# Kernel optimization log

Measured on AMD Instinct MI355X. Metric: run time of the kernel, lower is better.

## Reference

```python
"""Four-layer hybrid decoder trunk (Griffin-style parallel gated merge).

Each layer:
  h = RMSNorm(x)
  z = h @ W_in  -> [q | k | v (3 dilation groups x 8 heads x 64) | ssm input (512) | gate_attn (D) | gate_ssm (D)]
  A = dilated causal sliding-window attention (LongNet mixture of dilations, QK-norm, NoPE),
      groups combined per head slot by their softmax denominators, projected 512 -> D
  S = S5 complex-diagonal SSM (32 groups of 16 channels, 64 complex states each, ZOH),
      Re(C x) + D u, GELU, GLU whose two projections map 512 -> D
  x = x + (sigmoid(gate_attn) * A + sigmoid(gate_ssm) * S) @ W_out
  x = x + SwiGLU(RMSNorm(x))
Input x: (BATCH, SEQ, D_MODEL) float32; output: (BATCH, SEQ, D_MODEL).
"""
import math
import jax, jax.numpy as jnp
from jax import lax


D_MODEL = 1024
BATCH = 2
SEQ = 8192
DEPTH = 4

HEAD_DIM = 64
HEADS_PER_GROUP = D_MODEL // 2 // HEAD_DIM
ATTN_PATTERN = ((128, 1), (512, 4), (2048, 16))
N_ATTN_GROUPS = len(ATTN_PATTERN)
ATTN_WIDTH = HEADS_PER_GROUP * HEAD_DIM
QKV_GROUP_WIDTH = N_ATTN_GROUPS * ATTN_WIDTH
BLK = 128
SSM_WIDTH = D_MODEL // 2
SSM_GROUP = 16
SSM_GROUPS = SSM_WIDTH // SSM_GROUP
SSM_STATE = 64
DT_MIN = 1e-3
DT_MAX = 1e-1
D_FF = ((8 * D_MODEL + 3 * 256 - 1) // (3 * 256)) * 256
EPS = 1e-6
IN_COLS = 3 * QKV_GROUP_WIDTH + SSM_WIDTH + 2 * D_MODEL
SPLIT_POINTS = (QKV_GROUP_WIDTH, 2 * QKV_GROUP_WIDTH, 3 * QKV_GROUP_WIDTH,
                3 * QKV_GROUP_WIDTH + SSM_WIDTH, 3 * QKV_GROUP_WIDTH + SSM_WIDTH + D_MODEL)


def rms_norm(t, gain):
    t32 = t.astype(jnp.float32)
    y = t32 * lax.rsqrt(jnp.mean(t32 * t32, axis=-1, keepdims=True) + EPS) * gain.astype(jnp.float32)
    return y.astype(t.dtype)


def head_rms_norm(t, gain):
    t32 = t.astype(jnp.float32)
    return t32 * lax.rsqrt(jnp.mean(t32 * t32, axis=-1, keepdims=True) + EPS) * gain.astype(jnp.float32)


def dilated_window_attention(q, k, v, window, dilation):
    """Causal attention of position t to t, t-d, t-2d, ..., t-(window//d)*d.
    q, k, v: (B, L, H, E) float32. Returns o (B, L, H, E) and log-denominator (B, L, H).
    Positions are split into d residue classes (strided gather); within each class the
    pattern is a causal band of span window//d, evaluated on 128-query blocks against
    the previous + current key block."""
    b_, L, H, E = q.shape
    span = window // dilation
    unit = dilation * BLK
    Lp = -(-L // unit) * unit
    M = Lp // dilation
    nb = M // BLK

    def to_blocks(t):
        t = jnp.pad(t, ((0, 0), (0, Lp - L), (0, 0), (0, 0)))
        t = t.reshape(b_, M, dilation, H, E).transpose(0, 2, 3, 1, 4)
        return t.reshape(b_, dilation, H, nb, BLK, E)

    def with_prev(t):
        prev = jnp.pad(t[:, :, :, :-1], ((0, 0), (0, 0), (0, 0), (1, 0), (0, 0), (0, 0)))
        return jnp.concatenate([prev, t], axis=4)

    qb = to_blocks(q)
    kw = with_prev(to_blocks(k))
    vw = with_prev(to_blocks(v))
    s = jnp.einsum('brhnqe,brhnke->brhnqk', qb, kw) * (HEAD_DIM ** -0.5)
    qi = jnp.arange(BLK)[:, None]
    ki = jnp.arange(2 * BLK)[None, :]
    dist = BLK + qi - ki
    blk = jnp.arange(nb)[:, None, None]
    mask = (dist >= 0) & (dist <= span) & (blk * BLK + ki - BLK >= 0)
    s = jnp.where(mask, s, -jnp.inf)
    m = jnp.max(s, axis=-1, keepdims=True)
    p = jnp.exp(s - m)
    denom = jnp.sum(p, axis=-1, keepdims=True)
    o = jnp.einsum('brhnqk,brhnke->brhnqe', p, vw) / denom
    lse = (m + jnp.log(denom))[..., 0]
    o = o.reshape(b_, dilation, H, M, E).transpose(0, 3, 1, 2, 4).reshape(b_, Lp, H, E)[:, :L]
    lse = lse.reshape(b_, dilation, H, M).transpose(0, 3, 1, 2).reshape(b_, Lp, H)[:, :L]
    return o, lse


def dilated_attention(q, k, v, g_q, g_k):
    b_, L, _ = q.shape
    shape = (b_, L, N_ATTN_GROUPS, HEADS_PER_GROUP, HEAD_DIM)
    q = head_rms_norm(q.reshape(shape), g_q)
    k = head_rms_norm(k.reshape(shape), g_k)
    v = v.reshape(shape).astype(jnp.float32)
    outs, lses = [], []
    for gi, (window, dilation) in enumerate(ATTN_PATTERN):
        o, lse = dilated_window_attention(q[:, :, gi], k[:, :, gi], v[:, :, gi], window, dilation)
        outs.append(o)
        lses.append(lse)
    w = jax.nn.softmax(jnp.stack(lses, axis=0), axis=0)
    out = jnp.sum(w[..., None] * jnp.stack(outs, axis=0), axis=0)
    return out.reshape(b_, L, ATTN_WIDTH)


def _complex_linear_combine(e1, e2):
    a1r, a1i, b1r, b1i = e1
    a2r, a2i, b2r, b2i = e2
    ar = a2r * a1r - a2i * a1i
    ai = a2r * a1i + a2i * a1r
    br = a2r * b1r - a2i * b1i + b2r
    bi = a2r * b1i + a2i * b1r + b2i
    return (ar, ai, br, bi)


def s5_ssm(u, lam_re, lam_im, log_dt, b_re, b_im, c_re, c_im, d_skip):
    """u: (B, L, SSM_WIDTH). Groups of 16 channels drive a 64-state complex diagonal
    system (MIMO within group). ZOH: Abar = exp(L dt), Bbar = (Abar - 1)/L * B.
    Returns Re(C x_t) + D u_t, shape (B, L, SSM_WIDTH), float32."""
    b_, L, _ = u.shape
    u = u.astype(jnp.float32)
    lr = lam_re.astype(jnp.float32)
    li = lam_im.astype(jnp.float32)
    dt = jnp.exp(log_dt.astype(jnp.float32))[:, None]
    mag = jnp.exp(lr * dt)
    ang = li * dt
    abar_re = mag * jnp.cos(ang)
    abar_im = mag * jnp.sin(ang)
    nr = abar_re - 1.0
    ni = abar_im
    den = lr * lr + li * li
    cr = ((nr * lr + ni * li) / den)[..., None]
    ci = ((ni * lr - nr * li) / den)[..., None]
    br = b_re.astype(jnp.float32)
    bi = b_im.astype(jnp.float32)
    bbar_re = cr * br - ci * bi
    bbar_im = cr * bi + ci * br
    ug = u.reshape(b_, L, SSM_GROUPS, SSM_GROUP)
    bu_re = jnp.einsum('blgc,gpc->lbgp', ug, bbar_re)
    bu_im = jnp.einsum('blgc,gpc->lbgp', ug, bbar_im)
    a_re = jnp.broadcast_to(abar_re[None, None], (L, 1, SSM_GROUPS, SSM_STATE))
    a_im = jnp.broadcast_to(abar_im[None, None], (L, 1, SSM_GROUPS, SSM_STATE))
    _, _, xr, xi = lax.associative_scan(_complex_linear_combine, (a_re, a_im, bu_re, bu_im), axis=0)
    y = (jnp.einsum('lbgp,gcp->blgc', xr, c_re.astype(jnp.float32))
         - jnp.einsum('lbgp,gcp->blgc', xi, c_im.astype(jnp.float32)))
    return y.reshape(b_, L, SSM_WIDTH) + d_skip.astype(jnp.float32) * u


def setup_inputs(seed: int = 0) -> dict:
    key = jax.random.key(seed)
    ks = jax.random.split(key, 24)
    f32 = jnp.float32

    def normal(k, shape, scale):
        return jax.random.normal(k, shape, f32) * scale

    n_idx = jnp.arange(SSM_STATE, dtype=f32)
    return {
        "x": normal(ks[0], (BATCH, SEQ, D_MODEL), 1.0),
        "g_mix": 1.0 + normal(ks[1], (DEPTH, D_MODEL), 0.02),
        "w_in": normal(ks[2], (DEPTH, D_MODEL, IN_COLS), D_MODEL ** -0.5),
        "g_q": 1.0 + normal(ks[3], (DEPTH, HEAD_DIM), 0.02),
        "g_k": 1.0 + normal(ks[4], (DEPTH, HEAD_DIM), 0.02),
        "w_attn_proj": normal(ks[5], (DEPTH, ATTN_WIDTH, D_MODEL), ATTN_WIDTH ** -0.5),
        "lambda_re": -0.5 + normal(ks[6], (DEPTH, SSM_GROUPS, SSM_STATE), 0.01),
        "lambda_im": math.pi * n_idx + normal(ks[7], (DEPTH, SSM_GROUPS, SSM_STATE), 0.01),
        "log_dt": jax.random.uniform(ks[8], (DEPTH, SSM_GROUPS), f32, math.log(DT_MIN), math.log(DT_MAX)),
        "b_re": normal(ks[9], (DEPTH, SSM_GROUPS, SSM_STATE, SSM_GROUP), (2 * SSM_GROUP) ** -0.5),
        "b_im": normal(ks[10], (DEPTH, SSM_GROUPS, SSM_STATE, SSM_GROUP), (2 * SSM_GROUP) ** -0.5),
        "c_re": normal(ks[11], (DEPTH, SSM_GROUPS, SSM_GROUP, SSM_STATE), (2 * SSM_STATE) ** -0.5),
        "c_im": normal(ks[12], (DEPTH, SSM_GROUPS, SSM_GROUP, SSM_STATE), (2 * SSM_STATE) ** -0.5),
        "d_skip": normal(ks[13], (DEPTH, SSM_WIDTH), 1.0),
        "w_glu_a": normal(ks[14], (DEPTH, SSM_WIDTH, D_MODEL), SSM_WIDTH ** -0.5),
        "w_glu_b": normal(ks[15], (DEPTH, SSM_WIDTH, D_MODEL), SSM_WIDTH ** -0.5),
        "w_out": normal(ks[16], (DEPTH, D_MODEL, D_MODEL), D_MODEL ** -0.5),
        "g_ffn": 1.0 + normal(ks[17], (DEPTH, D_MODEL), 0.02),
        "w_ffn_gate": normal(ks[18], (DEPTH, D_MODEL, D_FF), D_MODEL ** -0.5),
        "w_ffn_up": normal(ks[19], (DEPTH, D_MODEL, D_FF), D_MODEL ** -0.5),
        "w_ffn_down": normal(ks[20], (DEPTH, D_FF, D_MODEL), D_FF ** -0.5),
    }


def reference(x, g_mix, w_in, g_q, g_k, w_attn_proj, lambda_re, lambda_im, log_dt,
              b_re, b_im, c_re, c_im, d_skip, w_glu_a, w_glu_b, w_out,
              g_ffn, w_ffn_gate, w_ffn_up, w_ffn_down):
    for l in range(DEPTH):
        h = rms_norm(x, g_mix[l])
        z = h @ w_in[l]
        q, k, v, u, gate_a, gate_s = jnp.split(z, SPLIT_POINTS, axis=-1)
        a = dilated_attention(q, k, v, g_q[l], g_k[l]).astype(x.dtype)
        a_out = a @ w_attn_proj[l]
        y = s5_ssm(u, lambda_re[l], lambda_im[l], log_dt[l], b_re[l], b_im[l],
                   c_re[l], c_im[l], d_skip[l])
        y = jax.nn.gelu(y).astype(x.dtype)
        s_out = (y @ w_glu_a[l]) * jax.nn.sigmoid(y @ w_glu_b[l])
        mix = jax.nn.sigmoid(gate_a) * a_out + jax.nn.sigmoid(gate_s) * s_out
        x = x + mix @ w_out[l]
        h2 = rms_norm(x, g_ffn[l])
        x = x + (jax.nn.silu(h2 @ w_ffn_gate[l]) * (h2 @ w_ffn_up[l])) @ w_ffn_down[l]
    return x
```

## Files before the change

kernel.hip:

```cpp
#include <hip/hip_runtime.h>
#include <hip/hip_cooperative_groups.h>
#include <cstdio>
#include <cstdint>
namespace cg = cooperative_groups;

#ifndef REP_MASK
#define REP_MASK 0
#endif
#ifndef REP_PH
#define REP_PH 0
#endif
#ifndef REP_ATT
#define REP_ATT 0
#endif
#ifndef SYNC_X
#define SYNC_X 1
#endif
#define NREP(k) (((REP_MASK >> (k)) & 1) ? 2 : 1)
#ifndef MK_SINGLE
#define MK_SINGLE 1
#endif

namespace pg8 {
#define PG8_LAS __attribute__((address_space(3)))
// ... 369 lines not shown
    const float* c_re = a.in[11 + zero] + (size_t)(l * 32 + g) * 1024; const float* c_im = a.in[12 + zero] + (size_t)(l * 32 + g) * 1024;
    const float ldt = a.in[8 + zero][l * 32 + g];
    const double INV_2PI = 0.15915494309189533577, TWO_PI = 6.283185307179586476925;
    float brv[2], biv[2], crv[2], civ[2], lrv[5], liv[5];
#pragma unroll
    for (int q = 0; q < 2; ++q) { const int i = tid + NTHR * q; brv[q] = b_re[i]; biv[q] = b_im[i]; crv[q] = c_re[i]; civ[q] = c_im[i]; }
#pragma unroll
    for (int q = 0; q < 5; ++q) { const int i = tid + NTHR * q, p = i & 63; lrv[q] = lam_re[p]; liv[q] = lam_im[p]; }
    const float dt = expf(ldt);
#pragma unroll
    for (int q = 0; q < 2; ++q) { const int i = tid + NTHR * q, p = i >> 4; const float lr = lam_re[p], li = lam_im[p];
        const double angle = (double)li * (double)dt; const double rr = angle - TWO_PI * rint(angle * INV_2PI);
        float sn, cs; sincosf((float)rr, &sn, &cs); const float mag = expf(lr * dt);
        const float nr = mag * cs - 1.0f, ni = mag * sn, den = lr * lr + li * li;
        const float cr = (nr * lr + ni * li) / den, ci = (ni * lr - nr * li) / den;
        bb[i * 2] = cr * brv[q] - ci * biv[q]; bb[i * 2 + 1] = cr * biv[q] + ci * brv[q];
        cc[i * 2] = crv[q]; cc[i * 2 + 1] = civ[q]; }
#pragma unroll
    for (int q = 0; q < 5; ++q) { const int i = tid + NTHR * q; if (i < 33 * 64) { const int j = i >> 6;
        const double angle = (double)liv[q] * (double)dt * (double)j; const double rr = angle - TWO_PI * rint(angle * INV_2PI);
        float sn, cs; sincosf((float)rr, &sn, &cs); const float mag = expf(lrv[q] * dt * (float)j);
        pw[i * 2] = mag * cs; pw[i * 2 + 1] = mag * sn; } }
    __syncthreads();
    bf16* KT = (bf16*)(tab + TB_KT) + (size_t)g * 32 * 256; bf16* E = (bf16*)(tab + TB_E) + (size_t)g * 128 * 512; bf16* P = (bf16*)(tab + TB_P) + (size_t)g * 512 * 128;
    float* AT = (float*)(tab + TB_AT) + g * 128;
    { const int j = tid >> 4, c = tid & 15; float acc16[16];
#pragma unroll
      for (int q = 0; q < 16; ++q) acc16[q] = 0.f;
      for (int p = 0; p < 64; ++p) { const float Cr = cc[(c * 64 + p) * 2], Ci = cc[(c * 64 + p) * 2 + 1], wr_ = pw[(j * 64 + p) * 2], wi_ = pw[(j * 64 + p) * 2 + 1];
          const float tr = Cr * wr_ - Ci * wi_, ti = Cr * wi_ + Ci * wr_; const f32x4* b4 = (const f32x4*)(bb + p * 32);
#pragma unroll
          for (int q = 0; q < 8; ++q) { const f32x4 bv = b4[q]; acc16[2 * q] += tr * bv.x - ti * bv.y; acc16[2 * q + 1] += tr * bv.z - ti * bv.w; } }
      u32x4 o0, o1; o0.x = pk2(acc16[0], acc16[1]); o0.y = pk2(acc16[2], acc16[3]); o0.z = pk2(acc16[4], acc16[5]); o0.w = pk2(acc16[6], acc16[7]);
      o1.x = pk2(acc16[8], acc16[9]); o1.y = pk2(acc16[10], acc16[11]); o1.z = pk2(acc16[12], acc16[13]); o1.w = pk2(acc16[14], acc16[15]);
      *(u32x4*)(KT + (size_t)tid * 16) = o0; *(u32x4*)(KT + (size_t)tid * 16 + 8) = o1; }
    for (int i8 = tid; i8 < 128 * 64; i8 += NTHR) { const int row = i8 >> 6, k8 = i8 & 63, p = row & 63, s_ = k8 >> 1, c0 = (k8 & 1) * 8, j = 31 - s_;
        const float wr_ = pw[(j * 64 + p) * 2], wi_ = pw[(j * 64 + p) * 2 + 1]; const f32x4* b4 = (const f32x4*)(bb + (p * 16 + c0) * 2); float v[8];
#pragma unroll
        for (int q = 0; q < 4; ++q) { const f32x4 bv = b4[q];
            v[2 * q] = (row < 64) ? (wr_ * bv.x - wi_ * bv.y) : (wr_ * bv.y + wi_ * bv.x); v[2 * q + 1] = (row < 64) ? (wr_ * bv.z - wi_ * bv.w) : (wr_ * bv.w + wi_ * bv.z); }
        u32x4 o; o.x = pk2(v[0], v[1]); o.y = pk2(v[2], v[3]); o.z = pk2(v[4], v[5]); o.w = pk2(v[6], v[7]);
        *(u32x4*)(E + (size_t)i8 * 8) = o; }
    for (int i8 = tid; i8 < 512 * 16; i8 += NTHR) { const int row = i8 >> 4, q0 = (i8 & 15) * 8, p0 = q0 & 63, t = row >> 4, c = row & 15, j = t + 1;
        const f32x4* c4 = (const f32x4*)(cc + (c * 64 + p0) * 2); const f32x4* w4 = (const f32x4*)(pw + (j * 64 + p0) * 2); float v[8];
#pragma unroll
        for (int q = 0; q < 4; ++q) { const f32x4 cv = c4[q], wv = w4[q];
            v[2 * q] = (q0 < 64) ? (cv.x * wv.x - cv.y * wv.y) : -(cv.x * wv.y + cv.y * wv.x); v[2 * q + 1] = (q0 < 64) ? (cv.z * wv.z - cv.w * wv.w) : -(cv.z * wv.w + cv.w * wv.z); }
        u32x4 o; o.x = pk2(v[0], v[1]); o.y = pk2(v[2], v[3]); o.z = pk2(v[4], v[5]); o.w = pk2(v[6], v[7]);
        *(u32x4*)(P + (size_t)i8 * 8) = o; }
    if (tid < 64) { AT[tid] = pw[(32 * 64 + tid) * 2]; AT[64 + tid] = pw[(32 * 64 + tid) * 2 + 1]; }
    __syncthreads();
}

constexpr int QP = 72, VP = 272;
constexpr int LQ_OFF = 0, LK_OFF = 128 * QP * 2, LV_OFF = LK_OFF + 256 * QP * 2;
constexpr size_t QPLANE = (size_t)2 * 3 * 8 * 8192 * 64;
struct AttnItem { int gi, h, b, n; size_t qrow0; };
__device__ __forceinline__ AttnItem attn_decode(int item) {
    AttnItem A; int it = item; const int rn = it & 63; it >>= 6; A.h = it & 7; it >>= 3; A.gi = it % 3; A.b = it / 3;
    const int dsh = 2 * A.gi, nbsh = 6 - dsh; const int r = rn >> nbsh; A.n = rn & ((1 << nbsh) - 1);
    A.qrow0 = ((size_t)(A.b * 3 + A.gi) * 8 + A.h) * 8192 + (size_t)r * (8192 >> dsh) + 128 * A.n;
    return A;
}
__device__ __forceinline__ void attn_load(const AttnItem& A, const bf16* QH, int tid, u32x4 (&qv)[2], u32x4 (&kv)[4], u32x4 (&vv)[4]) {
    const bf16* qp = QH + A.qrow0 * 64 + tid * 8;
#pragma unroll
    for (int rd = 0; rd < 2; ++rd) qv[rd] = *(const u32x4*)(qp + rd * 4096);
#pragma unroll
    for (int rd = 0; rd < 4; ++rd) {
        if (A.n > 0 || rd >= 2) { const bf16* p = qp + QPLANE + (rd - 2) * 4096; kv[rd] = *(const u32x4*)p; vv[rd] = *(const u32x4*)(p + QPLANE); }
        else { kv[rd] = (u32x4){0u, 0u, 0u, 0u}; vv[rd] = (u32x4){0u, 0u, 0u, 0u}; } }
}
__device__ __forceinline__ void attn_stage(const float* gq, const float* gk, unsigned char* lds, int tid, const u32x4 (&qv)[2], const u32x4 (&kv)[4], const u32x4 (&vv)[4]) {
    asm volatile("" : "+v"(tid));
    bf16* Qs = (bf16*)(lds + LQ_OFF); bf16* Ks = (bf16*)(lds + LK_OFF); bf16* Vt = (bf16*)(lds + LV_OFF);
    const int chunk = tid & 7, rowi = tid >> 3;
    float gqv[8], gkv[8];
#pragma unroll
    for (int i = 0; i < 8; ++i) { gqv[i] = gq[chunk * 8 + i] * 0.125f; gkv[i] = gk[chunk * 8 + i]; }
#pragma unroll
    for (int rd = 0; rd < 2; ++rd) { float f[8]; f[0] = bflo(qv[rd].x); f[1] = bfhi(qv[rd].x); f[2] = bflo(qv[rd].y); f[3] = bfhi(qv[rd].y); f[4] = bflo(qv[rd].z); f[5] = bfhi(qv[rd].z); f[6] = bflo(qv[rd].w); f[7] = bfhi(qv[rd].w);
        float ss = 0.f;
#pragma unroll
        for (int i = 0; i < 8; ++i) ss += f[i] * f[i];
        ss += __shfl_xor(ss, 1); ss += __shfl_xor(ss, 2); ss += __shfl_xor(ss, 4);
        const float rs = rsqrtf(ss * (1.f / 64.f) + EPS);
        u32x4 w; w.x = pk2(f[0] * rs * gqv[0], f[1] * rs * gqv[1]); w.y = pk2(f[2] * rs * gqv[2], f[3] * rs * gqv[3]); w.z = pk2(f[4] * rs * gqv[4], f[5] * rs * gqv[5]); w.w = pk2(f[6] * rs * gqv[6], f[7] * rs * gqv[7]);
        *(u32x4*)(Qs + (rowi + 64 * rd) * QP + chunk * 8) = w; }
#pragma unroll
    for (int rd = 0; rd < 4; ++rd) { float f[8]; f[0] = bflo(kv[rd].x); f[1] = bfhi(kv[rd].x); f[2] = bflo(kv[rd].y); f[3] = bfhi(kv[rd].y); f[4] = bflo(kv[rd].z); f[5] = bfhi(kv[rd].z); f[6] = bflo(kv[rd].w); f[7] = bfhi(kv[rd].w);
        float ss = 0.f;
#pragma unroll
        for (int i = 0; i < 8; ++i) ss += f[i] * f[i];
        ss += __shfl_xor(ss, 1); ss += __shfl_xor(ss, 2); ss += __shfl_xor(ss, 4);
        const float rs = rsqrtf(ss * (1.f / 64.f) + EPS);
        u32x4 w; w.x = pk2(f[0] * rs * gkv[0], f[1] * rs * gkv[1]); w.y = pk2(f[2] * rs * gkv[2], f[3] * rs * gkv[3]); w.z = pk2(f[4] * rs * gkv[4], f[5] * rs * gkv[5]); w.w = pk2(f[6] * rs * gkv[6], f[7] * rs * gkv[7]);
        const int ki = rowi + 64 * rd;
        *(u32x4*)(Ks + ki * QP + chunk * 8) = w;
        bf16* vp = Vt + (chunk * 8) * VP + (ki ^ (chunk << 2));
        vp[0 * VP] = (bf16)(vv[rd].x & 0xffffu); vp[1 * VP] = (bf16)(vv[rd].x >> 16); vp[2 * VP] = (bf16)(vv[rd].y & 0xffffu); vp[3 * VP] = (bf16)(vv[rd].y >> 16);
        vp[4 * VP] = (bf16)(vv[rd].z & 0xffffu); vp[5 * VP] = (bf16)(vv[rd].z >> 16); vp[6 * VP] = (bf16)(vv[rd].w & 0xffffu); vp[7 * VP] = (bf16)(vv[rd].w >> 16); }
}
__device__ __forceinline__ void attn_compute(const AttnItem& A, bf16* QH, float* LSE, unsigned char* lds, int tid) {
    asm volatile("" : "+v"(tid));
    const bf16* Qs = (const bf16*)(lds + LQ_OFF); const bf16* Ks = (const bf16*)(lds + LK_OFF); const bf16* Vt = (const bf16*)(lds + LV_OFF);
    const int n = A.n;
    const int w = tid >> 6, lane = tid & 63, fr = lane & 15, fq = lane >> 4, kt0 = w & ~1;
    bf16x8 qf[2];
#pragma unroll
    for (int kk = 0; kk < 2; ++kk) qf[kk] = *(const bf16x8*)(Qs + (16 * w + fr) * QP + 32 * kk + 8 * fq);
    f32x4 s[10];
#pragma unroll
    for (int t = 0; t < 10; ++t) { s[t] = (f32x4){0.f, 0.f, 0.f, 0.f};
#pragma unroll
        for (int kk = 0; kk < 2; ++kk) { const bf16x8 kf = *(const bf16x8*)(Ks + (16 * (kt0 + t) + fr) * QP + 32 * kk + 8 * fq); s[t] = __builtin_amdgcn_mfma_f32_16x16x32_bf16(kf, qf[kk], s[t], 0, 0, 0); }
    }
    const int qi = 16 * w + fr; float mx = -INFINITY;
    const int dbase = 16 * (kt0 - w) + 4 * fq - fr, kbase = 16 * kt0 + 4 * fq - ((n > 0) ? 0 : 128);
#pragma unroll
    for (int t = 0; t < 10; ++t)
#pragma unroll
        for (int j = 0; j < 4; ++j) { const int dlt = dbase + 16 * t + j; const int bad = (dlt | (128 - dlt) | (kbase + 16 * t + j)) >> 31;
            s[t][j] += __int_as_float(bad & (int)0xff800000); mx = fmaxf(mx, s[t][j]); }
    mx = fmaxf(mx, __shfl_xor(mx, 16)); mx = fmaxf(mx, __shfl_xor(mx, 32));
    float sum = 0.f;
#pragma unroll
    for (int t = 0; t < 10; ++t)
#pragma unroll
        for (int j = 0; j < 4; ++j) { const float p = __builtin_amdgcn_exp2f((s[t][j] - mx) * 1.44269504089f); s[t][j] = p; sum += p; }
    sum += __shfl_xor(sum, 16); sum += __shfl_xor(sum, 32);
    f32x4 o[4];
#pragma unroll
    for (int dt = 0; dt < 4; ++dt) o[dt] = (f32x4){0.f, 0.f, 0.f, 0.f};
#pragma unroll
    for (int jj = 0; jj < 5; ++jj) {
        u32x4 pw; pw.x = pk2(s[2 * jj][0], s[2 * jj][1]); pw.y = pk2(s[2 * jj][2], s[2 * jj][3]); pw.z = pk2(s[2 * jj + 1][0], s[2 * jj + 1][1]); pw.w = pk2(s[2 * jj + 1][2], s[2 * jj + 1][3]);
        const bf16x8 pf = __builtin_bit_cast(bf16x8, pw);
#pragma unroll
        for (int dt = 0; dt < 4; ++dt) { const int dd = 16 * dt + fr, sw = ((dd >> 3) & 7) << 2, kb = 32 * (kt0 / 2 + jj) + 4 * fq;
            const bf16* vr = Vt + dd * VP;
            const u32x2 lo = *(const u32x2*)(vr + (kb ^ sw)), hi = *(const u32x2*)(vr + ((kb + 16) ^ sw)); u32x4 vw; vw.x = lo.x; vw.y = lo.y; vw.z = hi.x; vw.w = hi.y;
            o[dt] = __builtin_amdgcn_mfma_f32_16x16x32_bf16(__builtin_bit_cast(bf16x8, vw), pf, o[dt], 0, 0, 0); } }
    const float inv = 1.0f / sum;
    const size_t prow = A.qrow0 + qi;
    bf16* op = QH + prow * 64 + 4 * fq;
#pragma unroll
    for (int dt = 0; dt < 4; ++dt) { u32x2 w2; w2.x = pk2(o[dt][0] * inv, o[dt][1] * inv); w2.y = pk2(o[dt][2] * inv, o[dt][3] * inv); *(u32x2*)(op + 16 * dt) = w2; }
    if (fq == 0) LSE[prow] = mx + logf(sum);
}

constexpr int ULP = 520;
__device__ __forceinline__ void ssm_stage_u(const bf16* UH, int g, int mt, unsigned char* lds, int tid) {
    const bf16* src = UH + ((size_t)g * 16384 + (size_t)mt * 2048) * 16;
    u32x4 v[8];
#pragma unroll
    for (int k = 0; k < 8; ++k) v[k] = *(const u32x4*)(src + (size_t)(tid + NTHR * k) * 8);
#pragma unroll
    for (int k = 0; k < 8; ++k) { const int i = tid + NTHR * k; *(u32x4*)(lds + (i >> 6) * (ULP * 2) + (i & 63) * 16) = v[k]; }
}
__device__ __forceinline__ void ssm_s1_item(int item, const bf16* UH, unsigned char* ws, const unsigned char* tab, unsigned char* lds, int tid) {
    const int g = item >> 3, mt = item & 7, w = tid >> 6, lane = tid & 63, fr = lane & 15, fq = lane >> 4;
    const bf16* E = (const bf16*)(tab + TB_E) + (size_t)g * 128 * 512; float* S = (float*)(ws + WS_S);
    const bf16* ep = E + (size_t)(16 * w + fr) * 512 + 8 * fq;
    bf16x8 ef[16];
#pragma unroll
    for (int ks = 0; ks < 16; ++ks) ef[ks] = *(const bf16x8*)(ep + 32 * ks);
    ssm_stage_u(UH, g, mt, lds, tid);
    __syncthreads();
    const bf16* UL = (const bf16*)lds;
    f32x4 acc[4];
#pragma unroll
    for (int mi = 0; mi < 4; ++mi) acc[mi] = (f32x4){0.f, 0.f, 0.f, 0.f};
#pragma unroll
    for (int ks = 0; ks < 16; ++ks)
#pragma unroll
        for (int mi = 0; mi < 4; ++mi) { const bf16x8 uf = *(const bf16x8*)(UL + (16 * mi + fr) * ULP + (2 * ks + (fq >> 1)) * 16 + 8 * (fq & 1)); acc[mi] = __builtin_amdgcn_mfma_f32_16x16x32_bf16(ef[ks], uf, acc[mi], 0, 0, 0); }
#pragma unroll
    for (int mi = 0; mi < 4; ++mi) *(f32x4*)(S + ((size_t)(64 * mt + 16 * mi + fr) * 32 + g) * 128 + 16 * w + 4 * fq) = acc[mi];
    __syncthreads();
}

__device__ __forceinline__ void ssm_carry_item(int item, unsigned char* ws, const unsigned char* tab, float* L, int tid) {
    const int b = item >> 5, g = item & 31;
    const float* S = (const float*)(ws + WS_S); bf16* XP = (bf16*)(ws + WS_XP); const float* AT = (const float*)(tab + TB_AT) + g * 128;
#pragma unroll 4
    for (int i = 0; i < 16; ++i) { const int idx = i * NTHR + tid, k = idx >> 5, q4 = idx & 31;
        *(f32x4*)(L + k * 128 + 4 * q4) = *(const f32x4*)(S + ((size_t)(b * CHB + k) * 32 + g) * 128 + 4 * q4); }
    __syncthreads();
    if (tid < 64) {
        const int p = tid; const float ar = AT[p], ai = AT[64 + p]; float xr = 0.f, xi = 0.f;
        bf16* xo = XP + ((size_t)(b * CHB) * 32 + g) * 128 + p;
#pragma unroll 8
        for (int k = 0; k < CHB; ++k) {
            xo[(size_t)k * 32 * 128] = (bf16)f2bf(xr); xo[(size_t)k * 32 * 128 + 64] = (bf16)f2bf(xi);
            const float sr = L[k * 128 + p], si = L[k * 128 + 64 + p];
            const float nr = ar * xr - ai * xi + sr, ni = ar * xi + ai * xr + si; xr = nr; xi = ni;
        }
// ... 120 lines not shown
            __builtin_amdgcn_fence(__ATOMIC_ACQUIRE, "agent");
            xb_add(&bar[XB_XGEN(b.x)], 1u);
            asm volatile("s_waitcnt vmcnt(0)" ::: "memory");
        } else {
            XB_SPIN(xb_ld(&bar[XB_XGEN(b.x)]) == gen, bar);
            __builtin_amdgcn_fence(__ATOMIC_ACQUIRE, "agent");
            asm volatile("s_waitcnt vmcnt(0)" ::: "memory");
        }
    }
    __syncthreads();
}

constexpr int KPL = 8, N_PHASES = 1 + KPL * DEPTH;
__global__ void __launch_bounds__(NTHR, 2) mega_fwd(Args a) {
    extern __shared__ __attribute__((aligned(16))) unsigned char lds[];
    cg::grid_group grid = cg::this_grid();
    LAS unsigned char* ldsl = (LAS unsigned char*)lds;
    volatile LAS unsigned* bst = (volatile LAS unsigned*)(ldsl + LDS_BYTES - 16);
    if (threadIdx.x < 2) bst[threadIdx.x] = 0u;
    __syncthreads();
    XcdBarrier xbar; xbar.bar = (unsigned*)a.ws; xbar.x = 0; xbar.st = bst;
    if (a.ph_hi - a.ph_lo > 1) xbar = xcd_barrier_post((unsigned*)a.ws, bst);
    int prep = 0;
    for (int ph = a.ph_lo; ph < a.ph_hi; ++ph) {
        int zero; asm volatile("s_mov_b32 %0, 0" : "=s"(zero));
        int tid = threadIdx.x; asm volatile("" : "+v"(tid));
        const int lane = tid & 63, wave = __builtin_amdgcn_readfirstlane(tid >> 6);
        const int G = (int)gridDim.x + zero, bx = (int)blockIdx.x + zero;
        const int gw = bx * NWAVES + wave, ngw = G * NWAVES;
        unsigned char* ws = a.ws + zero; float* outp = a.out + zero;
        bf16* WB = (bf16*)(ws + WS_WB); bf16* QH = (bf16*)(ws + WS_Z); bf16* UG = (bf16*)(ws + WS_Z + 144 * MiB); bf16* UH = (bf16*)(ws + WS_Z + 208 * MiB); bf16* AK = QH + QPLANE; bf16* ACT = (bf16*)(ws + WS_ACT); bf16* Y = (bf16*)(ws + WS_Y); float* LSE = (float*)(ws + WS_LSE);
        bf16* MIX = QH;
        float* SS1 = (float*)(ws + WS_S); float* SS2 = (float*)(ws + WS_S + MiB);
        if (ph == 0) {
            for (int rep = 0; rep < NREP(15); ++rep) phase_weights(a, zero, WB, (float*)lds, gw, ngw, wave, lane);
            __syncthreads();
            for (int rep = 0; rep < NREP(12); ++rep) {
            for (int g = bx; g < 32; g += G) ssm_pre_item(a, zero, 0, g, ws + WS_TAB, (float*)lds, tid);
            phase_xprep(a.in[zero], ACT, SS2, gw, ngw, lane); }
        } else {
            const int l = (ph - 1) / KPL, k = (ph - 1) % KPL;
            const bf16* wl = WB + (size_t)l * LAYER_W;
            const float* xin = (l == 0) ? a.in[zero] : outp;
            unsigned char* tab = ws + WS_TAB + (size_t)(l & 1) * TAB_STRIDE;
            if (k == 0) {
                pg8::Gemm gm{ACT, wl + OFF_IN, MTOK, INC, DM, DM}; pg8::StaticOrder S; S.init(MTOK, INC, G, bx);
                PG8_LAS float* rst = (PG8_LAS float*)(ldsl + 131088); int pbase = 0;
                { pg8::Unit u0; if (S.next(0, u0)) { pbase = (u0.pm & ~7) * 256; for (int i = tid; i < 2048; i += NTHR) rst[i] = pg8::row_rstd(SS2, (size_t)(pbase + i)); } }
                __syncthreads();
                pg8::EpiZ E{QH, UG, UH, SS2, rst, pbase};
                pg8::gemm_phase<pg8::EpiZ, pg8::StaticOrder, true, true>(ldsl, tid, gm, S, E);
            } else if (k == 1) {
                const float* gq = a.in[3 + zero] + l * 64; const float* gk = a.in[4 + zero] + l * 64;
                u32x4 qv[2], kv[4], vv[4], qv2[2], kv2[4], vv2[4];
#pragma unroll
                for (int i = 0; i < 4; ++i) { qv[i & 1] = (u32x4){0u, 0u, 0u, 0u}; kv[i] = (u32x4){0u, 0u, 0u, 0u}; vv[i] = (u32x4){0u, 0u, 0u, 0u}; qv2[i & 1] = (u32x4){0u, 0u, 0u, 0u}; kv2[i] = (u32x4){0u, 0u, 0u, 0u}; vv2[i] = (u32x4){0u, 0u, 0u, 0u}; }
                if (bx < 3072) { const AttnItem A0 = attn_decode(bx); attn_load(A0, QH, tid, qv, kv, vv); }
                if (bx + G < 3072) { const AttnItem A1 = attn_decode(bx + G); attn_load(A1, QH, tid, qv2, kv2, vv2); }
                for (int it = bx; it < 3072; it += 2 * G) {
                    { const AttnItem A = attn_decode(it);
                      attn_stage(gq, gk, lds, tid, qv, kv, vv);
                      __builtin_amdgcn_sched_barrier(0);
                      __syncthreads();
                      if (it + 2 * G < 3072) { const AttnItem An = attn_decode(it + 2 * G); attn_load(An, QH, tid, qv, kv, vv); }
                      __builtin_amdgcn_sched_barrier(0);
                      attn_compute(A, QH, LSE, lds, tid);
                      __builtin_amdgcn_sched_barrier(0);
                      __syncthreads(); }
                    if (it + G < 3072) { const AttnItem A = attn_decode(it + G);
                      attn_stage(gq, gk, lds, tid, qv2, kv2, vv2);
                      __builtin_amdgcn_sched_barrier(0);
                      __syncthreads();
                      if (it + 3 * G < 3072) { const AttnItem An = attn_decode(it + 3 * G); attn_load(An, QH, tid, qv2, kv2, vv2); }
                      __builtin_amdgcn_sched_barrier(0);
                      attn_compute(A, QH, LSE, lds, tid);
                      __builtin_amdgcn_sched_barrier(0);
                      __syncthreads(); }
                }
                for (int it = bx; it < 256; it += G) for (int rep = 0; rep < NREP(2); ++rep) ssm_s1_item(it, UH, ws, tab, lds, tid);
            } else if (k == 2) {
                if (G >= 256) {
                    if (bx < 64) { for (int rep = 0; rep < NREP(3); ++rep) ssm_carry_item(bx, ws, tab, (float*)lds, tid); }
                    else if (bx < 96) { if (l + 1 < DEPTH) for (int rep = 0; rep < NREP(11); ++rep) ssm_pre_item(a, zero, l + 1, bx - 64, ws + WS_TAB + (size_t)((l + 1) & 1) * TAB_STRIDE, (float*)lds, tid); }
                    else { for (int rep = 0; rep < NREP(10); ++rep) phase_merge(QH, AK, LSE, (bx - 96) * NTHR + tid, (G - 96) * NTHR); }
                } else {
                    for (int it = bx; it < 64; it += G) ssm_carry_item(it, ws, tab, (float*)lds, tid);
                    if (l + 1 < DEPTH) for (int g = bx; g < 32; g += G) ssm_pre_item(a, zero, l + 1, g, ws + WS_TAB + (size_t)((l + 1) & 1) * TAB_STRIDE, (float*)lds, tid);
                    phase_merge(QH, AK, LSE, bx * NTHR + tid, G * NTHR);
                }
            } else if (k == 3) {
                const float* dskip = a.in[13 + zero] + l * 512;
                for (int rep = 0; rep < NREP(4); ++rep) for (int it = bx; it < 256; it += G) ssm_s3_item(it, dskip, UH, Y, ws, tab, lds, tid);
            } else if (k == 4) {
                { pg8::Gemm gm{AK, wl + OFF_P, MTOK, DM, AW, AW}; pg8::StaticOrder S; S.init(MTOK, DM, G, bx);
                  pg8::EpiGate1 E{MIX, DM, UG, UGP};
                  pg8::gemm_phase<pg8::EpiGate1, pg8::StaticOrder, true, true>(ldsl, tid, gm, S, E); }
                { pg8::Gemm gm{Y, wl + OFF_GLU, MTOK, 2 * DM, AW, AW}; pg8::PairOrder S; S.base.init(MTOK, DM, G, bx);
                  pg8::EpiGlu E{MIX, DM, UG + 1024, UGP};
                  pg8::gemm_phase<pg8::EpiGlu, pg8::PairOrder, true, true>(ldsl, tid, gm, S, E); }
            } else if (k == 5) {
                pg8::Gemm gm{MIX, wl + OFF_OUT, MTOK, DM, DM, DM}; pg8::StaticOrder S; S.init(MTOK, DM, G, bx);
                pg8::EpiResid E{xin, outp, DM, ACT, SS1};
                pg8::gemm_phase<pg8::EpiResid, pg8::StaticOrder, true, true>(ldsl, tid, gm, S, E);
            } else if (k == 6) {
                pg8::Gemm gm{ACT, wl + OFF_GU, MTOK, 2 * DFF, DM, DM}; pg8::StaticOrder S; S.init(MTOK, 2 * DFF, G, bx);
                PG8_LAS float* rst = (PG8_LAS float*)(ldsl + 131088); int pbase = 0;
                { pg8::Unit u0; if (S.next(0, u0)) { pbase = (u0.pm & ~7) * 256; for (int i = tid; i < 2048; i += NTHR) rst[i] = pg8::row_rstd(SS1, (size_t)(pbase + i)); } }
                __syncthreads();
                pg8::EpiSwiglu E{QH, DFF, SS1, rst, pbase};
                pg8::gemm_phase<pg8::EpiSwiglu, pg8::StaticOrder, true, true>(ldsl, tid, gm, S, E);
            } else {
                pg8::Gemm gm{QH, wl + OFF_DN, MTOK, DM, DFF, DFF}; pg8::StaticOrder S; S.init(MTOK, DM, G, bx);
                pg8::EpiResid E{outp, outp, DM, ACT, SS2};
                pg8::gemm_phase<pg8::EpiResid, pg8::StaticOrder, true, true>(ldsl, tid, gm, S, E);
            }
        }
        if (REP_PH != 0 && ph > 0 && ((REP_PH >> ((ph - 1) % KPL)) & 1) && prep == 0) { prep = 1; --ph; xcd_barrier(xbar); continue; }
        prep = 0;
        if (ph + 1 < a.ph_hi) { if (ph == a.ph_lo) grid.sync(); else { for (int sx = 0; sx < SYNC_X; ++sx) xcd_barrier(xbar); } }
    }
}

extern "C" void kernel_launch(void* const* d_in, const int* in_sizes, int n_in, void* d_out, int out_size, void* d_ws, size_t ws_size, hipStream_t stream) {
    static int grid = 0;
    if (grid == 0) {
        if (n_in != 21 || in_sizes[0] != MTOK * DM || out_size != MTOK * DM || ws_size < WS_END) { fprintf(stderr, "kernel_launch: unexpected shapes / workspace (n_in %d, ws %zu)\n", n_in, ws_size); grid = -1; return; }
        int dev = 0, cus = 0, per_cu = 0;
        (void)hipGetDevice(&dev); (void)hipDeviceGetAttribute(&cus, hipDeviceAttributeMultiprocessorCount, dev);
        (void)hipFuncSetAttribute((const void*)mega_fwd, hipFuncAttributeMaxDynamicSharedMemorySize, LDS_BYTES);
        (void)hipOccupancyMaxActiveBlocksPerMultiprocessor(&per_cu, (const void*)mega_fwd, NTHR, LDS_BYTES);
// ... 19 lines not shown
```

Measured before the change: 3.418 ms.

## Process two query blocks per attention work item sharing a staged K/V window

Each attention work item now covers 256 queries against a 384-key window staged once in LDS, which halves the item count and cuts redundant K/V loads and QK-normalisation of the overlapping previous block. Q is loaded straight into registers and normalised in the MFMA fragment layout rather than staged in LDS. K and V fragment reads are software-pipelined with a three-slot register ring. The cost is more registers per thread and a larger LDS footprint, which may lower occupancy. There are also fewer items to spread across blocks.

```diff
diff --git a/kernel.hip b/kernel.hip
--- a/kernel.hip
+++ b/kernel.hip
@@ -445,43 +445,33 @@
     __syncthreads();
 }
 
-constexpr int QP = 72, VP = 272;
-constexpr int LQ_OFF = 0, LK_OFF = 128 * QP * 2, LV_OFF = LK_OFF + 256 * QP * 2;
+constexpr int QP = 72, VP = 400;
+constexpr int LK_OFF = 0, LV_OFF = 384 * QP * 2;
 constexpr size_t QPLANE = (size_t)2 * 3 * 8 * 8192 * 64;
-struct AttnItem { int gi, h, b, n; size_t qrow0; };
-__device__ __forceinline__ AttnItem attn_decode(int item) {
-    AttnItem A; int it = item; const int rn = it & 63; it >>= 6; A.h = it & 7; it >>= 3; A.gi = it % 3; A.b = it / 3;
-    const int dsh = 2 * A.gi, nbsh = 6 - dsh; const int r = rn >> nbsh; A.n = rn & ((1 << nbsh) - 1);
-    A.qrow0 = ((size_t)(A.b * 3 + A.gi) * 8 + A.h) * 8192 + (size_t)r * (8192 >> dsh) + 128 * A.n;
+struct AttnItem { int n0; size_t qrow0; };
+__device__ __forceinline__ AttnItem attn_decode(int sit) {
+    AttnItem A; int it = sit; const int rn2 = it & 31; it >>= 5; const int h = it & 7; it >>= 3; const int gi = it % 3, b = it / 3;
+    const int dsh = 2 * gi, psh = 5 - dsh;
+    const int r = rn2 >> psh; A.n0 = 2 * (rn2 & ((1 << psh) - 1));
+    A.qrow0 = ((size_t)(b * 3 + gi) * 8 + h) * 8192 + (size_t)r * (8192 >> dsh) + 128 * A.n0;
     return A;
 }
-__device__ __forceinline__ void attn_load(const AttnItem& A, const bf16* QH, int tid, u32x4 (&qv)[2], u32x4 (&kv)[4], u32x4 (&vv)[4]) {
-    const bf16* qp = QH + A.qrow0 * 64 + tid * 8;
-#pragma unroll
-    for (int rd = 0; rd < 2; ++rd) qv[rd] = *(const u32x4*)(qp + rd * 4096);
-#pragma unroll
-    for (int rd = 0; rd < 4; ++rd) {
-        if (A.n > 0 || rd >= 2) { const bf16* p = qp + QPLANE + (rd - 2) * 4096; kv[rd] = *(const u32x4*)p; vv[rd] = *(const u32x4*)(p + QPLANE); }
+__device__ __forceinline__ void attn_load(const AttnItem& A, const bf16* QH, int tid, u32x4 (&kv)[6], u32x4 (&vv)[6]) {
+    const bf16* kp = QH + QPLANE + (A.qrow0 - 128) * 64 + tid * 8;
+#pragma unroll
+    for (int rd = 0; rd < 6; ++rd) {
+        if (A.n0 > 0 || rd >= 2) { kv[rd] = *(const u32x4*)(kp + rd * 4096); vv[rd] = *(const u32x4*)(kp + QPLANE + rd * 4096); }
         else { kv[rd] = (u32x4){0u, 0u, 0u, 0u}; vv[rd] = (u32x4){0u, 0u, 0u, 0u}; } }
 }
-__device__ __forceinline__ void attn_stage(const float* gq, const float* gk, unsigned char* lds, int tid, const u32x4 (&qv)[2], const u32x4 (&kv)[4], const u32x4 (&vv)[4]) {
+__device__ __forceinline__ void attn_stage(const float* gk, unsigned char* lds, int tid, const u32x4 (&kv)[6], const u32x4 (&vv)[6]) {
     asm volatile("" : "+v"(tid));
-    bf16* Qs = (bf16*)(lds + LQ_OFF); bf16* Ks = (bf16*)(lds + LK_OFF); bf16* Vt = (bf16*)(lds + LV_OFF);
+    bf16* Ks = (bf16*)(lds + LK_OFF); bf16* Vt = (bf16*)(lds + LV_OFF);
     const int chunk = tid & 7, rowi = tid >> 3;
-    float gqv[8], gkv[8];
-#pragma unroll
-    for (int i = 0; i < 8; ++i) { gqv[i] = gq[chunk * 8 + i] * 0.125f; gkv[i] = gk[chunk * 8 + i]; }
-#pragma unroll
-    for (int rd = 0; rd < 2; ++rd) { float f[8]; f[0] = bflo(qv[rd].x); f[1] = bfhi(qv[rd].x); f[2] = bflo(qv[rd].y); f[3] = bfhi(qv[rd].y); f[4] = bflo(qv[rd].z); f[5] = bfhi(qv[rd].z); f[6] = bflo(qv[rd].w); f[7] = bfhi(qv[rd].w);
-        float ss = 0.f;
-#pragma unroll
-        for (int i = 0; i < 8; ++i) ss += f[i] * f[i];
-        ss += __shfl_xor(ss, 1); ss += __shfl_xor(ss, 2); ss += __shfl_xor(ss, 4);
-        const float rs = rsqrtf(ss * (1.f / 64.f) + EPS);
-        u32x4 w; w.x = pk2(f[0] * rs * gqv[0], f[1] * rs * gqv[1]); w.y = pk2(f[2] * rs * gqv[2], f[3] * rs * gqv[3]); w.z = pk2(f[4] * rs * gqv[4], f[5] * rs * gqv[5]); w.w = pk2(f[6] * rs * gqv[6], f[7] * rs * gqv[7]);
-        *(u32x4*)(Qs + (rowi + 64 * rd) * QP + chunk * 8) = w; }
-#pragma unroll
-    for (int rd = 0; rd < 4; ++rd) { float f[8]; f[0] = bflo(kv[rd].x); f[1] = bfhi(kv[rd].x); f[2] = bflo(kv[rd].y); f[3] = bfhi(kv[rd].y); f[4] = bflo(kv[rd].z); f[5] = bfhi(kv[rd].z); f[6] = bflo(kv[rd].w); f[7] = bfhi(kv[rd].w);
+    float gkv[8];
+#pragma unroll
+    for (int i = 0; i < 8; ++i) gkv[i] = gk[chunk * 8 + i];
+#pragma unroll
+    for (int rd = 0; rd < 6; ++rd) { float f[8]; f[0] = bflo(kv[rd].x); f[1] = bfhi(kv[rd].x); f[2] = bflo(kv[rd].y); f[3] = bfhi(kv[rd].y); f[4] = bflo(kv[rd].z); f[5] = bfhi(kv[rd].z); f[6] = bflo(kv[rd].w); f[7] = bfhi(kv[rd].w);
         float ss = 0.f;
 #pragma unroll
         for (int i = 0; i < 8; ++i) ss += f[i] * f[i];
@@ -494,22 +484,54 @@
         vp[0 * VP] = (bf16)(vv[rd].x & 0xffffu); vp[1 * VP] = (bf16)(vv[rd].x >> 16); vp[2 * VP] = (bf16)(vv[rd].y & 0xffffu); vp[3 * VP] = (bf16)(vv[rd].y >> 16);
         vp[4 * VP] = (bf16)(vv[rd].z & 0xffffu); vp[5 * VP] = (bf16)(vv[rd].z >> 16); vp[6 * VP] = (bf16)(vv[rd].w & 0xffffu); vp[7 * VP] = (bf16)(vv[rd].w >> 16); }
 }
-__device__ __forceinline__ void attn_compute(const AttnItem& A, bf16* QH, float* LSE, unsigned char* lds, int tid) {
+__device__ __forceinline__ void attn_qload(const AttnItem& A, const bf16* QH, int tid, u32x4 (&qr)[4]) {
+    const int w = tid >> 6, lane = tid & 63, fr = lane & 15, fq = lane >> 4;
+#pragma unroll
+    for (int m2 = 0; m2 < 2; ++m2) { const bf16* p = QH + (A.qrow0 + 32 * w + 16 * m2 + fr) * 64 + 8 * fq; qr[2 * m2] = *(const u32x4*)p; qr[2 * m2 + 1] = *(const u32x4*)(p + 32); }
+}
+__device__ __forceinline__ void attn_tile(const AttnItem& A, int m2, const u32x4 q0, const u32x4 q1, const float* gq, bf16* QH, float* LSE, unsigned char* lds, int tid) {
     asm volatile("" : "+v"(tid));
-    const bf16* Qs = (const bf16*)(lds + LQ_OFF); const bf16* Ks = (const bf16*)(lds + LK_OFF); const bf16* Vt = (const bf16*)(lds + LV_OFF);
-    const int n = A.n;
-    const int w = tid >> 6, lane = tid & 63, fr = lane & 15, fq = lane >> 4, kt0 = w & ~1;
+    const bf16* Ks = (const bf16*)(lds + LK_OFF); const bf16* Vt = (const bf16*)(lds + LV_OFF);
+    const int w = tid >> 6, lane = tid & 63, fr = lane & 15, fq = lane >> 4;
+    const int qi = 32 * w + 16 * m2 + fr;
+    const int ktn = (32 * w + 16 * m2) >> 4;
+    const int kt0 = (ktn & ~1) < 14 ? (ktn & ~1) : 14;
+    const size_t prow = A.qrow0 + qi;
     bf16x8 qf[2];
-#pragma unroll
-    for (int kk = 0; kk < 2; ++kk) qf[kk] = *(const bf16x8*)(Qs + (16 * w + fr) * QP + 32 * kk + 8 * fq);
+    { float f[16]; f[0] = bflo(q0.x); f[1] = bfhi(q0.x); f[2] = bflo(q0.y); f[3] = bfhi(q0.y); f[4] = bflo(q0.z); f[5] = bfhi(q0.z); f[6] = bflo(q0.w); f[7] = bfhi(q0.w);
+      f[8] = bflo(q1.x); f[9] = bfhi(q1.x); f[10] = bflo(q1.y); f[11] = bfhi(q1.y); f[12] = bflo(q1.z); f[13] = bfhi(q1.z); f[14] = bflo(q1.w); f[15] = bfhi(q1.w);
+      float ss = 0.f;
+#pragma unroll
+      for (int i = 0; i < 16; ++i) ss += f[i] * f[i];
+      ss += __shfl_xor(ss, 16); ss += __shfl_xor(ss, 32);
+      const float rs = rsqrtf(ss * (1.f / 64.f) + EPS) * 0.125f;
+      const f32x4 g0 = *(const f32x4*)(gq + 8 * fq), g1 = *(const f32x4*)(gq + 8 * fq + 4), g2 = *(const f32x4*)(gq + 32 + 8 * fq), g3 = *(const f32x4*)(gq + 32 + 8 * fq + 4);
+      u32x4 a, c;
+      a.x = pk2(f[0] * rs * g0.x, f[1] * rs * g0.y); a.y = pk2(f[2] * rs * g0.z, f[3] * rs * g0.w); a.z = pk2(f[4] * rs * g1.x, f[5] * rs * g1.y); a.w = pk2(f[6] * rs * g1.z, f[7] * rs * g1.w);
+      c.x = pk2(f[8] * rs * g2.x, f[9] * rs * g2.y); c.y = pk2(f[10] * rs * g2.z, f[11] * rs * g2.w); c.z = pk2(f[12] * rs * g3.x, f[13] * rs * g3.y); c.w = pk2(f[14] * rs * g3.z, f[15] * rs * g3.w);
+      qf[0] = __builtin_bit_cast(bf16x8, a); qf[1] = __builtin_bit_cast(bf16x8, c); }
     f32x4 s[10];
 #pragma unroll
-    for (int t = 0; t < 10; ++t) { s[t] = (f32x4){0.f, 0.f, 0.f, 0.f};
-#pragma unroll
-        for (int kk = 0; kk < 2; ++kk) { const bf16x8 kf = *(const bf16x8*)(Ks + (16 * (kt0 + t) + fr) * QP + 32 * kk + 8 * fq); s[t] = __builtin_amdgcn_mfma_f32_16x16x32_bf16(kf, qf[kk], s[t], 0, 0, 0); }
-    }
-    const int qi = 16 * w + fr; float mx = -INFINITY;
-    const int dbase = 16 * (kt0 - w) + 4 * fq - fr, kbase = 16 * kt0 + 4 * fq - ((n > 0) ? 0 : 128);
+    for (int t = 0; t < 10; ++t) s[t] = (f32x4){0.f, 0.f, 0.f, 0.f};
+    {
+        bf16x8 kf[3][4];
+        const bf16* kb0 = Ks + (16 * kt0 + fr) * QP + 8 * fq;
+#define ATT_LDK(pr, sl) do { _Pragma("unroll") for (int tt = 0; tt < 2; ++tt) _Pragma("unroll") for (int kk = 0; kk < 2; ++kk) kf[sl][tt * 2 + kk] = *(const bf16x8*)(kb0 + (16 * (2 * (pr) + tt)) * QP + 32 * kk); } while (0)
+        ATT_LDK(0, 0); ATT_LDK(1, 1);
+#pragma unroll
+        for (int pr = 0; pr < 5; ++pr) {
+            if (pr + 2 < 5) ATT_LDK(pr + 2, (pr + 2) % 3);
+            __builtin_amdgcn_sched_barrier(0);
+#pragma unroll
+            for (int tt = 0; tt < 2; ++tt)
+#pragma unroll
+                for (int kk = 0; kk < 2; ++kk) s[2 * pr + tt] = __builtin_amdgcn_mfma_f32_16x16x32_bf16(kf[pr % 3][tt * 2 + kk], qf[kk], s[2 * pr + tt], 0, 0, 0);
+            __builtin_amdgcn_sched_barrier(0);
+        }
+#undef ATT_LDK
+    }
+    float mx = -INFINITY;
+    const int dbase = 16 * kt0 + 4 * fq - qi, kbase = 16 * kt0 + 4 * fq - ((A.n0 > 0) ? 0 : 128);
 #pragma unroll
     for (int t = 0; t < 10; ++t)
 #pragma unroll
@@ -525,17 +547,24 @@
     f32x4 o[4];
 #pragma unroll
     for (int dt = 0; dt < 4; ++dt) o[dt] = (f32x4){0.f, 0.f, 0.f, 0.f};
-#pragma unroll
-    for (int jj = 0; jj < 5; ++jj) {
-        u32x4 pw; pw.x = pk2(s[2 * jj][0], s[2 * jj][1]); pw.y = pk2(s[2 * jj][2], s[2 * jj][3]); pw.z = pk2(s[2 * jj + 1][0], s[2 * jj + 1][1]); pw.w = pk2(s[2 * jj + 1][2], s[2 * jj + 1][3]);
-        const bf16x8 pf = __builtin_bit_cast(bf16x8, pw);
-#pragma unroll
-        for (int dt = 0; dt < 4; ++dt) { const int dd = 16 * dt + fr, sw = ((dd >> 3) & 7) << 2, kb = 32 * (kt0 / 2 + jj) + 4 * fq;
-            const bf16* vr = Vt + dd * VP;
-            const u32x2 lo = *(const u32x2*)(vr + (kb ^ sw)), hi = *(const u32x2*)(vr + ((kb + 16) ^ sw)); u32x4 vw; vw.x = lo.x; vw.y = lo.y; vw.z = hi.x; vw.w = hi.y;
-            o[dt] = __builtin_amdgcn_mfma_f32_16x16x32_bf16(__builtin_bit_cast(bf16x8, vw), pf, o[dt], 0, 0, 0); } }
+    {
+        u32x4 vf[3][4];
+#define ATT_LDV(jj_, sl) do { _Pragma("unroll") for (int dt = 0; dt < 4; ++dt) { const int dd = 16 * dt + fr, sw = ((dd >> 3) & 7) << 2, kb = 32 * (kt0 / 2 + (jj_)) + 4 * fq; const bf16* vr = Vt + dd * VP; \
+            const u32x2 lo = *(const u32x2*)(vr + (kb ^ sw)), hi = *(const u32x2*)(vr + ((kb + 16) ^ sw)); vf[sl][dt] = (u32x4){lo.x, lo.y, hi.x, hi.y}; } } while (0)
+        ATT_LDV(0, 0); ATT_LDV(1, 1);
+#pragma unroll
+        for (int jj = 0; jj < 5; ++jj) {
+            if (jj + 2 < 5) ATT_LDV(jj + 2, (jj + 2) % 3);
+            u32x4 pw; pw.x = pk2(s[2 * jj][0], s[2 * jj][1]); pw.y = pk2(s[2 * jj][2], s[2 * jj][3]); pw.z = pk2(s[2 * jj + 1][0], s[2 * jj + 1][1]); pw.w = pk2(s[2 * jj + 1][2], s[2 * jj + 1][3]);
+            const bf16x8 pf = __builtin_bit_cast(bf16x8, pw);
+            __builtin_amdgcn_sched_barrier(0);
+#pragma unroll
+            for (int dt = 0; dt < 4; ++dt) o[dt] = __builtin_amdgcn_mfma_f32_16x16x32_bf16(__builtin_bit_cast(bf16x8, vf[jj % 3][dt]), pf, o[dt], 0, 0, 0);
+            __builtin_amdgcn_sched_barrier(0);
+        }
+#undef ATT_LDV
+    }
     const float inv = 1.0f / sum;
-    const size_t prow = A.qrow0 + qi;
     bf16* op = QH + prow * 64 + 4 * fq;
 #pragma unroll
     for (int dt = 0; dt < 4; ++dt) { u32x2 w2; w2.x = pk2(o[dt][0] * inv, o[dt][1] * inv); w2.y = pk2(o[dt][2] * inv, o[dt][3] * inv); *(u32x2*)(op + 16 * dt) = w2; }
@@ -762,30 +791,23 @@
                 pg8::gemm_phase<pg8::EpiZ, pg8::StaticOrder, true, true>(ldsl, tid, gm, S, E);
             } else if (k == 1) {
                 const float* gq = a.in[3 + zero] + l * 64; const float* gk = a.in[4 + zero] + l * 64;
-                u32x4 qv[2], kv[4], vv[4], qv2[2], kv2[4], vv2[4];
-#pragma unroll
-                for (int i = 0; i < 4; ++i) { qv[i & 1] = (u32x4){0u, 0u, 0u, 0u}; kv[i] = (u32x4){0u, 0u, 0u, 0u}; vv[i] = (u32x4){0u, 0u, 0u, 0u}; qv2[i & 1] = (u32x4){0u, 0u, 0u, 0u}; kv2[i] = (u32x4){0u, 0u, 0u, 0u}; vv2[i] = (u32x4){0u, 0u, 0u, 0u}; }
-                if (bx < 3072) { const AttnItem A0 = attn_decode(bx); attn_load(A0, QH, tid, qv, kv, vv); }
-                if (bx + G < 3072) { const AttnItem A1 = attn_decode(bx + G); attn_load(A1, QH, tid, qv2, kv2, vv2); }
-                for (int it = bx; it < 3072; it += 2 * G) {
-                    { const AttnItem A = attn_decode(it);
-                      attn_stage(gq, gk, lds, tid, qv, kv, vv);
-                      __builtin_amdgcn_sched_barrier(0);
-                      __syncthreads();
-                      if (it + 2 * G < 3072) { const AttnItem An = attn_decode(it + 2 * G); attn_load(An, QH, tid, qv, kv, vv); }
-                      __builtin_amdgcn_sched_barrier(0);
-                      attn_compute(A, QH, LSE, lds, tid);
-                      __builtin_amdgcn_sched_barrier(0);
-                      __syncthreads(); }
-                    if (it + G < 3072) { const AttnItem A = attn_decode(it + G);
-                      attn_stage(gq, gk, lds, tid, qv2, kv2, vv2);
-                      __builtin_amdgcn_sched_barrier(0);
-                      __syncthreads();
-                      if (it + 3 * G < 3072) { const AttnItem An = attn_decode(it + 3 * G); attn_load(An, QH, tid, qv2, kv2, vv2); }
-                      __builtin_amdgcn_sched_barrier(0);
-                      attn_compute(A, QH, LSE, lds, tid);
-                      __builtin_amdgcn_sched_barrier(0);
-                      __syncthreads(); }
+                u32x4 kv[6], vv[6], qr[4], qn[4];
+#pragma unroll
+                for (int i = 0; i < 6; ++i) { kv[i] = (u32x4){0u, 0u, 0u, 0u}; vv[i] = (u32x4){0u, 0u, 0u, 0u}; qr[i & 3] = (u32x4){0u, 0u, 0u, 0u}; qn[i & 3] = (u32x4){0u, 0u, 0u, 0u}; }
+                if (bx < 1536) { const AttnItem A0 = attn_decode(bx); attn_load(A0, QH, tid, kv, vv); attn_qload(A0, QH, tid, qn); }
+                for (int it = bx; it < 1536; it += G) {
+                    const AttnItem A = attn_decode(it);
+                    attn_stage(gk, lds, tid, kv, vv);
+#pragma unroll
+                    for (int i = 0; i < 4; ++i) qr[i] = qn[i];
+                    __builtin_amdgcn_sched_barrier(0);
+                    __syncthreads();
+                    if (it + G < 1536) { const AttnItem An = attn_decode(it + G); attn_load(An, QH, tid, kv, vv); attn_qload(An, QH, tid, qn); }
+                    __builtin_amdgcn_sched_barrier(0);
+                    attn_tile(A, 0, qr[0], qr[1], gq, QH, LSE, lds, tid);
+                    attn_tile(A, 1, qr[2], qr[3], gq, QH, LSE, lds, tid);
+                    __builtin_amdgcn_sched_barrier(0);
+                    __syncthreads();
                 }
                 for (int it = bx; it < 256; it += G) for (int rep = 0; rep < NREP(2); ++rep) ssm_s1_item(it, UH, ws, tab, lds, tid);
             } else if (k == 2) {
```

Result: no change. 3.353 ms (-1.9%).
